# Optimization experiments

Hardware: AMD Instinct MI355X
Metric: run time of the kernel (lower is better)

## Reference

```python
import math
import jax
import jax.numpy as jnp
from jax import lax

D_MODEL = 2048
BATCH = 4
SEQ = 4096
DEPTH = 4

HEAD_DIM = 128
FOX_HEADS = 4
DIFF_HEADS = 4
DIFF_HALF = HEAD_DIM // 2
NSA_HEADS = 8
NSA_KV_HEADS = 2
CMP_BLOCK = 32
CMP_STRIDE = 16
CMP_HIDDEN = 256
SEL_BLOCK = 64
SEL_TOPK = 16
WINDOW = 512
Q_BLOCK = 128
D_FF = ((8 * D_MODEL + 3 * 256 - 1) // (3 * 256)) * 256
FOX_WIDTH = FOX_HEADS * HEAD_DIM
DIFF_WIDTH = DIFF_HEADS * HEAD_DIM
NSA_WIDTH = NSA_HEADS * HEAD_DIM
NSA_KV_WIDTH = NSA_KV_HEADS * HEAD_DIM
N_BRANCHES = 3
IN_SPLITS = (FOX_WIDTH, FOX_WIDTH, FOX_WIDTH, FOX_HEADS,
             DIFF_WIDTH, DIFF_WIDTH, DIFF_WIDTH,
             NSA_WIDTH, NSA_KV_WIDTH, NSA_KV_WIDTH, NSA_KV_WIDTH, NSA_KV_WIDTH,
             NSA_KV_WIDTH, NSA_KV_WIDTH, 3 * NSA_HEADS)
IN_COLS = sum(IN_SPLITS)
EPS = 1e-6
NEG_INF = -1e30
FORCE_SCORE = 1e4
FORGET_BIAS_CENTER = 3.0


def _rmsnorm(x, g):
    xf = x.astype(jnp.float32)
    y = xf * lax.rsqrt(jnp.mean(xf * xf, axis=-1, keepdims=True) + EPS)
    return (y * g.astype(jnp.float32)).astype(x.dtype)


def _alibi_slopes(n):
    return 2.0 ** (-8.0 * jnp.arange(1, n + 1, dtype=jnp.float32) / n)


def _split_cols(t, widths):
    out, start = [], 0
    for w in widths:
        out.append(t[..., start:start + w])
        start += w
    return out


def _heads(t, n):
    b, s, _ = t.shape
    return t.reshape(b, s, n, -1).transpose(0, 2, 1, 3)


def _merge_heads(t):
    b, n, s, d = t.shape
    return t.transpose(0, 2, 1, 3).reshape(b, s, n * d)


def _fox_attention(q, k, v, log_f):
    b, h, s, d = q.shape
    nb = s // Q_BLOCK
    scale = d ** -0.5
    cum = jnp.cumsum(log_f, axis=-1)
    kpos = jnp.arange(s)
    q_blk = q.reshape(b, h, nb, Q_BLOCK, d).transpose(2, 0, 1, 3, 4)
    c_blk = cum.reshape(b, h, nb, Q_BLOCK).transpose(2, 0, 1, 3)

    def block(args):
        i, qi, ci = args
        qpos = i * Q_BLOCK + jnp.arange(Q_BLOCK)
        sc = jnp.einsum('bhqd,bhkd->bhqk', qi, k).astype(jnp.float32) * scale
        sc = sc + ci[..., :, None] - cum[..., None, :]
        sc = jnp.where(kpos[None, :] <= qpos[:, None], sc, NEG_INF)
        p = jax.nn.softmax(sc, axis=-1).astype(v.dtype)
        return jnp.einsum('bhqk,bhkd->bhqd', p, v)

    o = lax.map(block, (jnp.arange(nb), q_blk, c_blk))
    return o.transpose(1, 2, 0, 3, 4).reshape(b, h, s, d)


def _diff_attention(q, k, v, lam, lam_init, slopes, subln):
    b, h, s, _, dh = q.shape
    d = v.shape[-1]
    nb = s // Q_BLOCK
    scale = dh ** -0.5
    kpos = jnp.arange(s)
    sl = slopes[None, :, None, None, None]
    q_blk = q.reshape(b, h, nb, Q_BLOCK, 2, dh).transpose(2, 0, 1, 3, 4, 5)

    def block(args):
        i, qi = args
        qpos = i * Q_BLOCK + jnp.arange(Q_BLOCK)
        dist = qpos[:, None] - kpos[None, :]
        sc = jnp.einsum('bhqcd,bhkcd->bhcqk', qi, k).astype(jnp.float32) * scale
        sc = jnp.where(dist >= 0, sc - sl * dist.astype(jnp.float32), NEG_INF)
        p = jax.nn.softmax(sc, axis=-1)
        a = p[:, :, 0] - lam * p[:, :, 1]
        return jnp.einsum('bhqk,bhkd->bhqd', a.astype(v.dtype), v)

    o = lax.map(block, (jnp.arange(nb), q_blk))
    o = o.transpose(1, 2, 0, 3, 4).reshape(b, h, s, d)
    return _rmsnorm(o, subln) * (1.0 - lam_init)


def _compress(kv, pos, w1, w2):
    s = kv.shape[2]
    nc = (s - CMP_BLOCK) // CMP_STRIDE + 1
    idx = jnp.arange(nc)[:, None] * CMP_STRIDE + jnp.arange(CMP_BLOCK)[None, :]
    blocks = kv[:, :, idx, :] + pos
    flat = blocks.reshape(blocks.shape[0], blocks.shape[1], nc, CMP_BLOCK * HEAD_DIM)
    return jax.nn.silu(flat @ w1) @ w2


def _nsa_attention(q, k_c, v_c, k_s, v_s, k_w, v_w, gates, slopes):
    b, h, s, d = q.shape
    g = k_s.shape[1]
    r = h // g
    nb = s // Q_BLOCK
    nc = k_c.shape[2]
    nsel = s // SEL_BLOCK
    topk = min(SEL_TOPK, nsel)
    scale = d ** -0.5
    cmp_start = jnp.arange(nc) * CMP_STRIDE
    cmp_end = cmp_start + CMP_BLOCK - 1
    sel_start = jnp.arange(nsel) * SEL_BLOCK
    overlap = ((cmp_start[:, None] < sel_start[None, :] + SEL_BLOCK)
               & (cmp_end[:, None] >= sel_start[None, :])).astype(jnp.float32)
    blk_id = jnp.arange(nsel)
    sl = slopes.reshape(g, r)[None, :, :, None, None]
    q_blk = q.reshape(b, g, r, nb, Q_BLOCK, d).transpose(3, 0, 1, 2, 4, 5)
    g_blk = gates.reshape(b, g, r, nb, Q_BLOCK, 3).transpose(3, 0, 1, 2, 4, 5)
    pad = jnp.zeros((b, g, WINDOW, d), k_w.dtype)
    kw_pad = jnp.concatenate([pad, k_w], axis=2)
    vw_pad = jnp.concatenate([pad, v_w], axis=2)
    bi = jnp.arange(b)[:, None, None, None]
    gidx = jnp.arange(g)[None, :, None, None]

    def block(args):
        i, qi, gate_i = args
        qpos = i * Q_BLOCK + jnp.arange(Q_BLOCK)
        dist_c = qpos[:, None] - cmp_end[None, :]
        valid_c = dist_c >= 0
        sc = jnp.einsum('bgrqd,bgcd->bgrqc', qi, k_c).astype(jnp.float32) * scale
        sc = jnp.where(valid_c, sc - sl * dist_c.astype(jnp.float32), NEG_INF)
        p_c = jax.nn.softmax(sc, axis=-1) * jnp.any(valid_c, axis=-1)[:, None]
        o_cmp = jnp.einsum('bgrqc,bgcd->bgrqd', p_c.astype(v_c.dtype), v_c)
        imp = jnp.einsum('bgrqc,cj->bgqj', p_c, overlap)
        cur = qpos // SEL_BLOCK
        valid_s = blk_id[None, :] <= cur[:, None]
        forced = ((blk_id[None, :] == 0) | (blk_id[None, :] == cur[:, None])
                  | (blk_id[None, :] == cur[:, None] - 1))
        imp = jnp.where(valid_s, jnp.where(forced, FORCE_SCORE, imp), -1.0)
        _, top = lax.top_k(imp, topk)
        tok = (top[..., None] * SEL_BLOCK + jnp.arange(SEL_BLOCK)).reshape(b, g, Q_BLOCK, topk * SEL_BLOCK)
        ks = k_s[bi, gidx, tok]
        vs = v_s[bi, gidx, tok]
        dist_s = (qpos[None, None, :, None] - tok)[:, :, None]
        ss = jnp.einsum('bgrqd,bgqnd->bgrqn', qi, ks).astype(jnp.float32) * scale
        ss = jnp.where(dist_s >= 0, ss - sl * dist_s.astype(jnp.float32), NEG_INF)
        o_sel = jnp.einsum('bgrqn,bgqnd->bgrqd', jax.nn.softmax(ss, axis=-1).astype(vs.dtype), vs)
        kw = lax.dynamic_slice_in_dim(kw_pad, i * Q_BLOCK, WINDOW + Q_BLOCK, axis=2)
        vw = lax.dynamic_slice_in_dim(vw_pad, i * Q_BLOCK, WINDOW + Q_BLOCK, axis=2)
        kpos = i * Q_BLOCK - WINDOW + jnp.arange(WINDOW + Q_BLOCK)
        dist_w = qpos[:, None] - kpos[None, :]
        valid_w = (dist_w >= 0) & (dist_w < WINDOW) & (kpos[None, :] >= 0)
        sw = jnp.einsum('bgrqd,bgkd->bgrqk', qi, kw).astype(jnp.float32) * scale
        sw = jnp.where(valid_w, sw - sl * dist_w.astype(jnp.float32), NEG_INF)
        o_win = jnp.einsum('bgrqk,bgkd->bgrqd', jax.nn.softmax(sw, axis=-1).astype(vw.dtype), vw)
        return gate_i[..., 0:1] * o_cmp + gate_i[..., 1:2] * o_sel + gate_i[..., 2:3] * o_win

    o = lax.map(block, (jnp.arange(nb), q_blk, g_blk))
    return o.transpose(1, 2, 3, 0, 4, 5).reshape(b, h, s, d)


def _hybrid_mixer(h, w_in, f_bias, lam_vec, subln, cmp_pos, cmp_w1, cmp_w2,
                  wb_fox, wb_diff, wb_nsa, w_gate, w_out, lam_init):
    b, s, _ = h.shape
    (fq, fk, fv, ff, dq, dk, dv, nq, nkc, nvc, nks, nvs, nkw, nvw, ng) = _split_cols(h @ w_in, IN_SPLITS)
    log_f = jax.nn.log_sigmoid(ff.astype(jnp.float32) + f_bias.astype(jnp.float32)).transpose(0, 2, 1)
    o_fox = _fox_attention(_heads(fq, FOX_HEADS), _heads(fk, FOX_HEADS), _heads(fv, FOX_HEADS), log_f)
    lv = lam_vec.astype(jnp.float32)
    lam = jnp.exp(jnp.sum(lv[0] * lv[1])) - jnp.exp(jnp.sum(lv[2] * lv[3])) + lam_init
    dq2 = dq.reshape(b, s, DIFF_HEADS, 2, DIFF_HALF).transpose(0, 2, 1, 3, 4)
    dk2 = dk.reshape(b, s, DIFF_HEADS, 2, DIFF_HALF).transpose(0, 2, 1, 3, 4)
    o_diff = _diff_attention(dq2, dk2, _heads(dv, DIFF_HEADS), lam, lam_init,
                             _alibi_slopes(DIFF_HEADS), subln)
    k_cmp = _compress(_heads(nkc, NSA_KV_HEADS), cmp_pos[0], cmp_w1[0], cmp_w2[0])
    v_cmp = _compress(_heads(nvc, NSA_KV_HEADS), cmp_pos[1], cmp_w1[1], cmp_w2[1])
    nsa_gates = jax.nn.sigmoid(ng).reshape(b, s, NSA_HEADS, 3).transpose(0, 2, 1, 3)
    o_nsa = _nsa_attention(_heads(nq, NSA_HEADS), k_cmp, v_cmp,
                           _heads(nks, NSA_KV_HEADS), _heads(nvs, NSA_KV_HEADS),
                           _heads(nkw, NSA_KV_HEADS), _heads(nvw, NSA_KV_HEADS),
                           nsa_gates, _alibi_slopes(NSA_HEADS))
    y_fox = _merge_heads(o_fox) @ wb_fox
    y_diff = _merge_heads(o_diff) @ wb_diff
    y_nsa = _merge_heads(o_nsa) @ wb_nsa
    gate = jax.nn.sigmoid(h @ w_gate).reshape(b, s, N_BRANCHES, D_MODEL)
    merged = gate[:, :, 0] * y_fox + gate[:, :, 1] * y_diff + gate[:, :, 2] * y_nsa
    return merged @ w_out


def _swiglu(h, w_up, w_down):
    gate, up = _split_cols(h @ w_up, (D_FF, D_FF))
    return (jax.nn.silu(gate) * up) @ w_down


def setup_inputs(seed: int = 0) -> dict:
    key = jax.random.key(seed)
    ks = jax.random.split(key, 16)
    L, D = DEPTH, D_MODEL

    def nrm(k, shape, scale):
        return jax.random.normal(k, shape, jnp.float32) * scale

    return {
        "x": nrm(ks[0], (BATCH, SEQ, D), 1.0),
        "w_in": nrm(ks[1], (L, D, IN_COLS), D ** -0.5),
        "fox_forget_bias": FORGET_BIAS_CENTER + nrm(ks[2], (L, FOX_HEADS), 0.5),
        "diff_lambda": nrm(ks[3], (L, 4, DIFF_HALF), 0.1),
        "diff_subln": 1.0 + nrm(ks[4], (L, HEAD_DIM), 0.05),
        "nsa_cmp_pos": nrm(ks[5], (L, 2, CMP_BLOCK, HEAD_DIM), 0.1),
        "nsa_cmp_w1": nrm(ks[6], (L, 2, CMP_BLOCK * HEAD_DIM, CMP_HIDDEN), (CMP_BLOCK * HEAD_DIM) ** -0.5),
        "nsa_cmp_w2": nrm(ks[7], (L, 2, CMP_HIDDEN, HEAD_DIM), CMP_HIDDEN ** -0.5),
        "w_branch_fox": nrm(ks[8], (L, FOX_WIDTH, D), FOX_WIDTH ** -0.5),
        "w_branch_diff": nrm(ks[9], (L, DIFF_WIDTH, D), DIFF_WIDTH ** -0.5),
        "w_branch_nsa": nrm(ks[10], (L, NSA_WIDTH, D), NSA_WIDTH ** -0.5),
        "w_gate": nrm(ks[11], (L, D, N_BRANCHES * D), D ** -0.5),
        "w_out": nrm(ks[12], (L, D, D), D ** -0.5),
        "norm_gains": 1.0 + nrm(ks[13], (L, 4, D), 0.05),
        "w_ffn_up": nrm(ks[14], (L, D, 2 * D_FF), D ** -0.5),
        "w_ffn_down": nrm(ks[15], (L, D_FF, D), D_FF ** -0.5),
    }


def reference(x, w_in, fox_forget_bias, diff_lambda, diff_subln, nsa_cmp_pos, nsa_cmp_w1, nsa_cmp_w2,
              w_branch_fox, w_branch_diff, w_branch_nsa, w_gate, w_out, norm_gains, w_ffn_up, w_ffn_down):
    for l in range(DEPTH):
        lam_init = 0.8 - 0.6 * math.exp(-0.3 * l)
# ... rest of the reference not shown
```

## Files before the change

### kernel.hip

```cpp
#include <hip/hip_runtime.h>
#include <cstdio>
#include <cstdint>
#include <cmath>

#define LAS __attribute__((address_space(3)))
typedef unsigned short bf16_t;
typedef short bf16x8 __attribute__((ext_vector_type(8)));
typedef short s16x4 __attribute__((ext_vector_type(4)));
typedef float f32x4 __attribute__((ext_vector_type(4)));
typedef float f32x16 __attribute__((ext_vector_type(16)));
typedef unsigned u32x4 __attribute__((ext_vector_type(4)));
typedef unsigned u32x2 __attribute__((ext_vector_type(2)));

constexpr int T = 16384, DM = 2048, NBATCH = 4, SEQ = 4096, NLAYER = 4;
constexpr int IN_COLS = 5660, DFF = 5632, HD = 128;
constexpr int N1 = 12032;
constexpr int NSLOT = 44;
constexpr float EPS = 1e-6f;

constexpr int SL_FQ = 0, SL_FK = 4, SL_FV = 8, SL_DQ = 12, SL_DK = 16, SL_DV = 20, SL_NQ = 24, SL_NKC = 32, SL_NVC = 34, SL_NKS = 36, SL_NVS = 38, SL_NKW = 40, SL_NVW = 42;

constexpr size_t al256(size_t x) { return (x + 255) & ~(size_t)255; }
constexpr size_t WS_CTL   = 0;
constexpr size_t CTL_BYTES = 131072;
// ... 100 lines not shown
#define PG8_WAIT_L(n) asm volatile("s_waitcnt lgkmcnt(" #n ")" ::: "memory")
#define PG8_BAR __builtin_amdgcn_s_barrier()
#define PG8_SCHED __builtin_amdgcn_sched_barrier(0)
    Unit cur, nxt; int ui = 0;
    if (!S.next(0, cur)) return;
    f32x4 acc[2][2][4][2];
#pragma unroll
    for (int a = 0; a < 2; ++a)
#pragma unroll
        for (int b = 0; b < 2; ++b)
#pragma unroll
            for (int m = 0; m < 4; ++m)
#pragma unroll
                for (int n = 0; n < 2; ++n) acc[a][b][m][n] = (f32x4){0.f, 0.f, 0.f, 0.f};
    bf16x8 At[4][2], B0[2][2], B1[2][2];
    const char* cA = (const char*)g.A + (size_t)cur.pm * tstepA + (size_t)cur.ko * 2; const char* cB = (const char*)g.Bt + (size_t)cur.pn * tstepB + (size_t)cur.ko * 2;
    PG8_STAGE(PG8_SB(0, 0), cB, voffB); PG8_STAGE(PG8_SB(0, 1), cB + hstepB, voffB); PG8_STAGE(PG8_SA(0, 0), cA, voffA); PG8_STAGE(PG8_SA(0, 1), cA + hstepA, voffA);
    if (wr == 1) PG8_BAR;
    PG8_WAIT_V(2); PG8_BAR;
    PG8_STAGE(PG8_SB(1, 0), cB + kstep, voffB); PG8_STAGE(PG8_SA(1, 0), cA + kstep, voffA); PG8_STAGE(PG8_SB(1, 1), cB + hstepB + kstep, voffB);
    PG8_WAIT_V(6); PG8_BAR;
    for (;;) {
        const bool has_next = S.next(ui + 1, nxt);
        const char* nA = has_next ? (const char*)g.A + (size_t)nxt.pm * tstepA + (size_t)nxt.ko * 2 : cA; const char* nB = has_next ? (const char*)g.Bt + (size_t)nxt.pn * tstepB + (size_t)nxt.ko * 2 : cB;
        for (int t = 0; t < nt; t += 2) {
            if constexpr (Epi::HOOK) { if (t == Epi::H1 || t == Epi::H2) E.mid(acc, cur, t, wr, wc, fr, fq); }
            const bool last = (t == nt - 2);
            const char* a1 = cA + (size_t)(t + 1) * kstep;
            const char* a2 = last ? nA : cA + (size_t)(t + 2) * kstep; const char* b2 = last ? nB : cB + (size_t)(t + 2) * kstep;
            const char* a3 = a2 + kstep; const char* b3 = b2 + kstep;
            PG8_LDB(B0, 0, 0); PG8_LDB(B1, 0, 1); PG8_SCHED; PG8_LDA(At, 0, 0); PG8_STAGE(PG8_SA(1, 1), a1 + hstepA, voffA);
            PG8_WAIT_V(8); PG8_WAIT_L(0); PG8_BAR; PG8_MMA(0, 0, At, B0); PG8_MMA(0, 1, At, B1); PG8_BAR; PG8_SCHED;
            PG8_LDA(At, 0, 1); PG8_STAGE(PG8_SB(0, 0), b2, voffB); PG8_STAGE(PG8_SB(0, 1), b2 + hstepB, voffB); PG8_STAGE(PG8_SA(0, 0), a2, voffA);
            PG8_WAIT_V(8); PG8_WAIT_L(0); PG8_BAR; PG8_MMA(1, 0, At, B0); PG8_MMA(1, 1, At, B1); PG8_BAR; PG8_SCHED;
            PG8_LDB(B0, 1, 0); PG8_LDB(B1, 1, 1); PG8_SCHED; PG8_LDA(At, 1, 0); PG8_STAGE(PG8_SA(0, 1), a2 + hstepA, voffA);
            PG8_WAIT_V(8); PG8_WAIT_L(0); PG8_BAR; PG8_MMA(0, 0, At, B0); PG8_MMA(0, 1, At, B1); PG8_BAR; PG8_SCHED;
            PG8_LDA(At, 1, 1); PG8_STAGE(PG8_SB(1, 0), b3, voffB); PG8_STAGE(PG8_SB(1, 1), b3 + hstepB, voffB); PG8_STAGE(PG8_SA(1, 0), a3, voffA);
            PG8_WAIT_V(8); PG8_WAIT_L(0); PG8_BAR; PG8_MMA(1, 0, At, B0); PG8_MMA(1, 1, At, B1); PG8_BAR; PG8_SCHED;
        }
        if (wr == 0) PG8_BAR;
        E(acc, cur, wr, wc, fr, fq);
        if (!has_next) break;
#pragma unroll
        for (int a = 0; a < 2; ++a)
#pragma unroll
            for (int b = 0; b < 2; ++b)
#pragma unroll
                for (int m = 0; m < 4; ++m)
#pragma unroll
                    for (int n = 0; n < 2; ++n) acc[a][b][m][n] = (f32x4){0.f, 0.f, 0.f, 0.f};
        cur = nxt; cA = nA; cB = nB; ++ui;
        if (wr == 1) PG8_BAR;
    }
    PG8_WAIT_V(0);
    PG8_BAR;
#undef PG8_SA
#undef PG8_SB
#undef PG8_STAGE
#undef PG8_LDA
#undef PG8_LDB
#undef PG8_MMA
#undef PG8_WAIT_V
#undef PG8_WAIT_L
#undef PG8_BAR
#undef PG8_SCHED
}

__device__ __forceinline__ u32x4 pack8(const f32x4 v0, const f32x4 v1) { u32x4 w; w.x = cvt_pk_bf16(v0[0], v0[1]); w.y = cvt_pk_bf16(v0[2], v0[3]); w.z = cvt_pk_bf16(v1[0], v1[1]); w.w = cvt_pk_bf16(v1[2], v1[3]); return w; }

struct Epi1 {
    static constexpr bool PERM = true, HOOK = false; static constexpr int H1 = -1, H2 = -1;
    bf16_t* qkv; float* logf; float* nsag; bf16_t* gates; const float* fbias; const float* rstd; unsigned* kbound;
    __device__ __forceinline__ void operator()(const Acc& acc, const Unit& u, int wr, int wc, int fr, int fq) const {
        const int row0 = u.pm * BM + wr * 64 + fr;
        if (u.pn < 22) {
#pragma unroll
            for (int ai = 0; ai < 2; ++ai)
#pragma unroll
                for (int m = 0; m < 4; ++m) { const int r = row0 + ai * HALF + m * 16, b = r >> 12, s = r & 4095;
#pragma unroll
                    for (int bj = 0; bj < 2; ++bj) { const int slot = 2 * u.pn + bj;
                        bf16_t* dst = qkv + (((size_t)(slot * 4 + b) * SEQ + s) * HD + wc * 32 + 8 * fq);
                        *(u32x4*)dst = pack8(acc[ai][bj][m][0], acc[ai][bj][m][1]); } }
            if (u.pn == 8 || u.pn == 9 || u.pn == 18 || u.pn == 20) {
                float pmx[2] = {0.f, 0.f};
#pragma unroll
                for (int ai = 0; ai < 2; ++ai)
#pragma unroll
                    for (int m = 0; m < 4; ++m) {
#pragma unroll
                        for (int bj = 0; bj < 2; ++bj) { const f32x4 v0 = acc[ai][bj][m][0], v1 = acc[ai][bj][m][1];
                            const float ss = ((v0[0] * v0[0] + v0[1] * v0[1]) + (v0[2] * v0[2] + v0[3] * v0[3])) + ((v1[0] * v1[0] + v1[1] * v1[1]) + (v1[2] * v1[2] + v1[3] * v1[3]));
                            pmx[bj] = fmaxf(pmx[bj], ss); } }
#pragma unroll
                for (int bj = 0; bj < 2; ++bj) { float v = pmx[bj]; v = fmaxf(v, SWZ_XOR(v, 1)); v = fmaxf(v, SWZ_XOR(v, 2)); v = fmaxf(v, SWZ_XOR(v, 4)); v = fmaxf(v, SWZ_XOR(v, 8));
                    const int kr = u.pn < 10 ? (2 * u.pn + bj) - 16 : (u.pn == 18 ? 16 + bj : 18 + bj);
                    if (fr == 0) atomicMax(kbound + ((kr * 4 + (row0 >> 12)) * 16 + 4 * wc + fq), __float_as_uint(v)); }
            }
        } else if (u.pn == 22) {
            if (wc == 0) {
#pragma unroll
                for (int ai = 0; ai < 2; ++ai)
#pragma unroll
                    for (int m = 0; m < 4; ++m) { const int r = row0 + ai * HALF + m * 16;
#pragma unroll
                        for (int n = 0; n < 2; ++n)
#pragma unroll
                            for (int i = 0; i < 4; ++i) { const int c = 8 * fq + 4 * n + i; const float v = acc[ai][0][m][n][i];
                                if (c < 4) { const float z = v + fbias[c]; logf[(size_t)r * 4 + c] = fminf(z, 0.f) - log1pf(expf(-fabsf(z))); }
                                else if (c < 28) nsag[(size_t)r * 24 + (c - 4)] = 1.0f / (1.0f + expf(-v)); } }
            }
        } else {
            const int pg = u.pn - 23, bidx = pg >> 3, colt = (pg & 7) * 256;
            unsigned char* gq = (unsigned char*)gates;
#pragma unroll
            for (int ai = 0; ai < 2; ++ai)
#pragma unroll
                for (int m = 0; m < 4; ++m) { const int r = row0 + ai * HALF + m * 16;
#pragma unroll
                    for (int bj = 0; bj < 2; ++bj) { const f32x4 v0 = acc[ai][bj][m][0], v1 = acc[ai][bj][m][1]; u32x2 w = {0u, 0u};
#pragma unroll
                        for (int i = 0; i < 4; ++i) {
                            w.x = __builtin_amdgcn_cvt_pk_u8_f32(fmaxf(sigmoidf_(v0[i]) * 255.f, 1.f), i, w.x); w.y = __builtin_amdgcn_cvt_pk_u8_f32(fmaxf(sigmoidf_(v1[i]) * 255.f, 1.f), i, w.y); }
                        *(u32x2*)(gq + (((size_t)bidx * T + r) * DM + colt + bj * HALF + wc * 32 + 8 * fq)) = w; } }
        }
    }
};

struct Epi2 {
    static constexpr bool PERM = true, HOOK = true; static constexpr int H1 = 8, H2 = 16;
    const bf16_t* gates; bf16_t* out;
    __device__ __forceinline__ void mid(Acc& acc, const Unit& u, int t, int wr, int wc, int fr, int fq) const {
        int row0 = u.pm * BM + wr * 64 + fr; asm volatile("" : "+v"(row0));
        const unsigned char* ga = (const unsigned char*)gates + (t == H1 ? (size_t)0 : (size_t)T * DM); const unsigned char* gb = ga + (size_t)T * DM;
        u32x2 av[2][4][2], bv[2][4][2];
#pragma unroll
        for (int ai = 0; ai < 2; ++ai)
#pragma unroll
            for (int m = 0; m < 4; ++m)
#pragma unroll
                for (int bj = 0; bj < 2; ++bj) { const size_t o = (size_t)(row0 + ai * HALF + m * 16) * DM + u.pn * BM + bj * HALF + wc * 32 + 8 * fq;
                    av[ai][m][bj] = *(const u32x2*)(ga + o); bv[ai][m][bj] = *(const u32x2*)(gb + o); }
#pragma unroll
        for (int ai = 0; ai < 2; ++ai)
#pragma unroll
            for (int m = 0; m < 4; ++m)
#pragma unroll
                for (int bj = 0; bj < 2; ++bj)
#pragma unroll
                    for (int e = 0; e < 8; ++e) { const unsigned wa = e < 4 ? av[ai][m][bj].x : av[ai][m][bj].y, wb = e < 4 ? bv[ai][m][bj].x : bv[ai][m][bj].y;
                        const float fa = (float)((wa >> (8 * (e & 3))) & 255u), fb = (float)((wb >> (8 * (e & 3))) & 255u);
                        acc[ai][bj][m][e >> 2][e & 3] *= fa * __builtin_amdgcn_rcpf(fb); }
    }
    __device__ __forceinline__ void operator()(const Acc& acc, const Unit& u, int wr, int wc, int fr, int fq) const {
        const int row0 = u.pm * BM + wr * 64 + fr; const unsigned char* g2 = (const unsigned char*)gates + (size_t)2 * T * DM;
        u32x2 gv[2][4][2];
#pragma unroll
        for (int ai = 0; ai < 2; ++ai)
#pragma unroll
            for (int m = 0; m < 4; ++m)
#pragma unroll
                for (int bj = 0; bj < 2; ++bj) gv[ai][m][bj] = *(const u32x2*)(g2 + (size_t)(row0 + ai * HALF + m * 16) * DM + u.pn * BM + bj * HALF + wc * 32 + 8 * fq);
#pragma unroll
        for (int ai = 0; ai < 2; ++ai)
#pragma unroll
            for (int m = 0; m < 4; ++m) { const int r = row0 + ai * HALF + m * 16;
#pragma unroll
                for (int bj = 0; bj < 2; ++bj) { const size_t o = (size_t)r * DM + u.pn * BM + bj * HALF + wc * 32 + 8 * fq;
                    f32x4 v0 = acc[ai][bj][m][0], v1 = acc[ai][bj][m][1];
#pragma unroll
                    for (int i = 0; i < 4; ++i) { v0[i] *= (float)((gv[ai][m][bj].x >> (8 * i)) & 255u) * (1.f / 255.f); v1[i] *= (float)((gv[ai][m][bj].y >> (8 * i)) & 255u) * (1.f / 255.f); }
                    *(u32x4*)(out + o) = pack8(v0, v1); } }
    }
};

struct BranchOrder {
    StaticOrder base;
    __host__ __device__ void init(int M, int N, int G_, int c_) { base.init(M, N, G_, c_); }
    __host__ __device__ bool next(int i, Unit& u) const { if (!base.next(i >> 2, u)) return false; u.ko = 512 * (i & 3); return true; }
// ... 172 lines not shown
__device__ __forceinline__ void softmax_step(f32x16& p0, f32x16& p1, float& m, float& l, f32x16* o, const float sc2) {
    float mx = fmaxf(p0[0], p1[0]);
#pragma unroll
    for (int i = 1; i < 16; ++i) mx = fmaxf(mx, fmaxf(p0[i], p1[i]));
    { auto rr = __builtin_amdgcn_permlane32_swap(__float_as_uint(mx), __float_as_uint(mx), false, false); mx = fmaxf(__uint_as_float(rr[0]), __uint_as_float(rr[1])); }
    constexpr float THR2 = 11.0f;
    if (!__all((mx - m) * sc2 <= THR2)) { const float mn = fmaxf(m, mx); const float alpha = __builtin_amdgcn_exp2f((m - mn) * sc2); l *= alpha;
#pragma unroll
        for (int d = 0; d < 4; ++d)
#pragma unroll
            for (int i = 0; i < 16; ++i) o[d][i] *= alpha;
        m = mn; }
    const float nm = -m * sc2;
    float ps = 0.f;
#pragma unroll
    for (int i = 0; i < 16; ++i) { p0[i] = __builtin_amdgcn_exp2f(fmaf(p0[i], sc2, nm)); p1[i] = __builtin_amdgcn_exp2f(fmaf(p1[i], sc2, nm)); ps += p0[i] + p1[i]; }
    l += ps;
}
__device__ __forceinline__ bf16x8 pfrag(const f32x16& p, int s) {
    u32x4 w; w.x = cvt_pk_bf16(p[8 * s + 0], p[8 * s + 1]); w.y = cvt_pk_bf16(p[8 * s + 2], p[8 * s + 3]); w.z = cvt_pk_bf16(p[8 * s + 4], p[8 * s + 5]); w.w = cvt_pk_bf16(p[8 * s + 6], p[8 * s + 7]);
    return *reinterpret_cast<bf16x8*>(&w);
}
__device__ __forceinline__ void pv_tile(f32x16* o, const LAS unsigned char* sb, const int* va, const f32x16& p0, const f32x16& p1) {
    bf16x8 pf[4]; pf[0] = pfrag(p0, 0); pf[1] = pfrag(p0, 1); pf[2] = pfrag(p1, 0); pf[3] = pfrag(p1, 1);
    s16x4 vl[2][4], vh[2][4];
#define PV_LOAD(d, par) do { _Pragma("unroll") for (int ks = 0; ks < 4; ++ks) { const LAS unsigned char* a_ = sb + KT + va[d] + 4096 * ks; \
        vl[par][ks] = __builtin_amdgcn_ds_read_tr16_b64_v4i16((LAS s16x4*)a_); vh[par][ks] = __builtin_amdgcn_ds_read_tr16_b64_v4i16((LAS s16x4*)(a_ + 2048)); } } while (0)
    PV_LOAD(0, 0);
#pragma unroll
    for (int d = 0; d < 4; ++d) {
        if (d + 1 < 4) PV_LOAD(d + 1, (d + 1) & 1);
#pragma unroll
        for (int ks = 0; ks < 4; ++ks) {
            const s16x4 lo = vl[d & 1][ks], hh = vh[d & 1][ks];
            const bf16x8 vf = {lo[0], lo[1], lo[2], lo[3], hh[0], hh[1], hh[2], hh[3]};
            o[d] = __builtin_amdgcn_mfma_f32_32x32x16_bf16(vf, pf[ks], o[d], 0, 0, 0);
        }
        __builtin_amdgcn_sched_barrier(0);
    }
#undef PV_LOAD
}
__device__ __forceinline__ float half_sum(float v) { auto rr = __builtin_amdgcn_permlane32_swap(__float_as_uint(v), __float_as_uint(v), false, false); return __uint_as_float(rr[0]) + __uint_as_float(rr[1]); }

__device__ __forceinline__ int queue_next(unsigned* ctr, LAS int* slot, const int wv) {
    __syncthreads();
    if (TID_OPAQUE(wv) == 0) { unsigned long long ca = (unsigned long long)ctr; asm volatile("" : "+s"(ca));
        *slot = (int)__hip_atomic_fetch_add((unsigned*)ca, 1u, __ATOMIC_RELAXED, __HIP_MEMORY_SCOPE_AGENT); }
    __syncthreads();
    return *slot;
}

template <int NSTG, bool CUM, class KF, class DJF, class BODY>
__device__ __forceinline__ void tile_loop(int NT, LAS unsigned char* lds, const bf16_t* Kg, const bf16_t* Vg, const float* cm, int tid, int wv, const KF& kf, const DJF& djf, const BODY& body) {
    const int lane = tid & 63;
    const DmaOff dof = dma_offsets(wv, lane);
#define TL_ISSUE(i, stg) do { const int i_ = (i) < NT ? (i) : NT - 1; const int k0_ = kf(i_); LAS unsigned char* sb_ = lds + (stg) * STG; dma_tile(sb_, Kg, Vg, k0_, dof, wv); \
        if (CUM) { if (wv == 0) __builtin_amdgcn_global_load_lds((const unsigned*)(cm + k0_ + lane), (LAS unsigned*)(sb_ + KT + VT), 4, 0, 0); } \
        else if (tid < 64) { const float fr_ = (float)tid, dj_ = djf(i_); *(LAS u32x4*)(sb_ + KT + VT + tid * 16) = (u32x4){cvt_pk_bf16(fr_, fr_), cvt_pk_bf16(dj_, dj_), 0u, 0u}; } } while (0)
#define TL_WAIT() do { if (NSTG == 3) asm volatile("s_waitcnt vmcnt(4) lgkmcnt(0)" ::: "memory"); else asm volatile("s_waitcnt vmcnt(0) lgkmcnt(0)" ::: "memory"); \
        __builtin_amdgcn_s_barrier(); asm volatile("" ::: "memory"); } while (0)
    TL_ISSUE(0, 0);
    if (NSTG == 3) TL_ISSUE(1, 1);
    TL_WAIT();
    if (NSTG == 3) {
        for (int t = 0; t < NT; t += 3) {
            TL_ISSUE(t + 2, 2); body(t, lds); TL_WAIT();
            if (t + 1 >= NT) break;
            TL_ISSUE(t + 3, 0); body(t + 1, lds + STG); TL_WAIT();
            if (t + 2 >= NT) break;
            TL_ISSUE(t + 4, 1); body(t + 2, lds + 2 * STG); TL_WAIT();
        }
    } else {
        for (int t = 0; t < NT; t += 2) {
            TL_ISSUE(t + 1, 1); body(t, lds); TL_WAIT();
            if (t + 1 >= NT) break;
            TL_ISSUE(t + 2, 0); body(t + 1, lds + STG); TL_WAIT();
        }
    }
    asm volatile("s_waitcnt vmcnt(0)" ::: "memory"); __builtin_amdgcn_s_barrier(); asm volatile("" ::: "memory");
#undef TL_ISSUE
#undef TL_WAIT
}

__device__ __forceinline__ void fox_item(int bh, int xb, LAS unsigned char* lds, const bf16_t* qkv, const float* cum, bf16_t* attb, const int wv) {
    const int tid = TID_OPAQUE(wv);
    const int wid = wv, lane = tid & 63, r32 = lane & 31, hi = lane >> 5;
    const int b = bh >> 2, h = bh & 3, q0 = xb * 256, qw = q0 + 32 * wid, qi = qw + r32;
    const bf16_t* Qg = qkv + ((size_t)((SL_FQ + h) * 4 + b) * SEQ) * HD; const bf16_t* Kg = qkv + ((size_t)((SL_FK + h) * 4 + b) * SEQ) * HD; const bf16_t* Vg = qkv + ((size_t)((SL_FV + h) * 4 + b) * SEQ) * HD;
    const float* cm = cum + (size_t)bh * SEQ;
    bf16x8 qf[8]; load_q(qf, Qg + (size_t)qi * HD, hi);
    bf16x8 qaug; { u32x4 w = {0u, 0u, 0u, 0u}; qaug = *reinterpret_cast<bf16x8*>(&w); }
    const int NT = 4 * (xb + 1);
    int ka[8], va[4];
#pragma unroll
    for (int s = 0; s < 8; ++s) ka[s] = kaddr(lane, 2 * s + hi);
#pragma unroll
    for (int d = 0; d < 4; ++d) va[d] = vaddr(lane, d);
    f32x16 o[4];
#pragma unroll
    for (int d = 0; d < 4; ++d)
#pragma unroll
        for (int i = 0; i < 16; ++i) o[d][i] = 0.f;
    float m = -1e30f, l = 0.f;
    constexpr float SCN = 0.08838834764831845f, SC2 = SCN * LOG2E, CINV = 1.0f / SCN;
    const float cq0 = cm[q0];
    auto kf = [&](int i) { return 64 * i; };
    auto djf = [&](int) { return 0.f; };
    auto body = [&](int t, LAS unsigned char* sb) {
        const int key0 = 64 * t;
        if (key0 <= qw + 31) {
            f32x16 p0, p1;
            qk_tile<8, false>(p0, p1, sb, ka, 0, qf, qaug);
            const LAS float* cb = (const LAS float*)(sb + KT + VT);
#pragma unroll
            for (int g = 0; g < 4; ++g) {
                const f32x4 c0 = *(const LAS f32x4*)(cb + 8 * g + 4 * hi), c1 = *(const LAS f32x4*)(cb + 32 + 8 * g + 4 * hi);
#pragma unroll
                for (int e = 0; e < 4; ++e) { const int i = 4 * g + e; p0[i] = fmaf(cq0 - c0[e], CINV, p0[i]); p1[i] = fmaf(cq0 - c1[e], CINV, p1[i]); }
            }
            if (key0 + 63 > qw) {
                asm volatile("; masked tile: keep this a real branch (rare path)");
                const int dq = qi - key0 - 4 * hi;
#pragma unroll
                for (int i = 0; i < 16; ++i) { const int c = (i & 3) + 8 * (i >> 2); p0[i] = c > dq ? NEG_INF : p0[i]; p1[i] = c + 32 > dq ? NEG_INF : p1[i]; }
            }
            softmax_step(p0, p1, m, l, o, SC2);
            pv_tile(o, sb, va, p0, p1);
        }
    };
    tile_loop<3, true>(NT, lds, Kg, Vg, cm, tid, wv, kf, djf, body);
    const float inv = 1.0f / half_sum(l);
    bf16_t* orow = attb + ((size_t)(b * SEQ + qi)) * DM + h * HD;
#pragma unroll
    for (int d = 0; d < 4; ++d)
#pragma unroll
        for (int g = 0; g < 4; ++g) { u32x2 w; w.x = cvt_pk_bf16(o[d][4 * g] * inv, o[d][4 * g + 1] * inv); w.y = cvt_pk_bf16(o[d][4 * g + 2] * inv, o[d][4 * g + 3] * inv);
            *(u32x2*)(orow + 32 * d + 8 * g + 4 * hi) = w; }
}

__device__ __forceinline__ void diff_map_step(f32x16* o, float& m, float& l, const LAS unsigned char* sb, const int* ka, int kaa, const int* va, const bf16x8* qf, const bf16x8 qaug,
                                              bool needmask, int dq  ) {
    f32x16 p0, p1;
    qk_tile<4, true>(p0, p1, sb, ka, kaa, qf, qaug);
    if (needmask) {
        asm volatile("; masked tile: keep this a real branch (rare path)");
#pragma unroll
        for (int i = 0; i < 16; ++i) { const int c = (i & 3) + 8 * (i >> 2); p0[i] = c > dq ? NEG_INF : p0[i]; p1[i] = c + 32 > dq ? NEG_INF : p1[i]; } }
    softmax_step(p0, p1, m, l, o, 0.125f * LOG2E);
    pv_tile(o, sb, va, p0, p1);
}
constexpr int L_DX = 0;
__device__ __forceinline__ void diff_item(int bh, int xb, LAS unsigned char* lds, const bf16_t* qkv, const unsigned* kbound, const float* lamv, const float* subln, float lam_init, float oml, bf16_t* attb, const int wv) {
    const int tid = TID_OPAQUE(wv);
    const int wid = wv, lane = tid & 63, r32 = lane & 31, hi = lane >> 5, rw = wid & 3, mp = wid >> 2;
    const int b = bh >> 2, h = bh & 3, q0 = xb * 128, qw = q0 + 32 * rw, qi = qw + r32;
    const bf16_t* Qg = qkv + ((size_t)((SL_DQ + h) * 4 + b) * SEQ) * HD; const bf16_t* Kg = qkv + ((size_t)((SL_DK + h) * 4 + b) * SEQ) * HD; const bf16_t* Vg = qkv + ((size_t)((SL_DV + h) * 4 + b) * SEQ) * HD;
    bf16x8 qf[4];
#pragma unroll
    for (int s = 0; s < 4; ++s) qf[s] = *(const bf16x8*)(Qg + (size_t)qi * HD + 64 * mp + 16 * s + 8 * hi);
    const float a0 = exp2f(-2.0f * (float)(h + 1)) * 8.0f;
    const bf16x8 qaug = make_qaug(a0, 64.0f * a0, hi);
    const int NTall = 2 * (xb + 1), j0 = 2 * xb;
    int ka[4], va[4]; const int kaa = r32 * 16;
#pragma unroll
    for (int s = 0; s < 4; ++s) ka[s] = kaddr(lane, 2 * s + hi + 8 * mp);
#pragma unroll
    for (int d = 0; d < 4; ++d) va[d] = vaddr(lane, d);
    int t0w;
    { float qs = 0.f;
#pragma unroll
      for (int s = 0; s < 4; ++s)
#pragma unroll
          for (int e = 0; e < 8; ++e) { const float v = bf2f((bf16_t)qf[s][e]); qs = fmaf(v, v, qs); }
      qs = wave_max(half_sum(qs));
      float ks = 0.f;
#pragma unroll
      for (int pp = 0; pp < 8; ++pp) ks += __uint_as_float(kbound[(h * 4 + b) * 16 + 8 * mp + pp]);
      const float bound = 2.0f * sqrtf(qs * ks) * 1.02f * (0.125f * LOG2E);
      const float X = (36.0f + bound) / (exp2f(-2.0f * (float)(h + 1)) * LOG2E);
      const float v = ((float)(qw - 63) - X) * (1.0f / 64.0f);
      t0w = v > 0.f ? (int)ceilf(v) : 0; if (t0w > NTall - 1) t0w = NTall - 1; }
    LAS int* t0s = (LAS int*)(lds + L_T0S);
    if (tid == 0) *t0s = NTall;
    __syncthreads();
    if (lane == 0) __hip_atomic_fetch_min(t0s, t0w, __ATOMIC_RELAXED, __HIP_MEMORY_SCOPE_WORKGROUP);
    __syncthreads();
    const int t0 = *t0s, NT = NTall - t0;
    f32x16 o[4];
#pragma unroll
    for (int d = 0; d < 4; ++d)
#pragma unroll
        for (int i = 0; i < 16; ++i) o[d][i] = 0.f;
    float m = -1e30f, l = 0.f;
    auto kf = [&](int i) { return 64 * (i + t0); };
    auto djf = [&](int i) { return (float)(i + t0 - j0); };
    auto body = [&](int ti, LAS unsigned char* sb) {
        const int t = ti + t0, key0 = 64 * t;
        if (key0 <= qw + 31 && t >= t0w) {
            const bool needmask = key0 + 63 > qw; const int dq = qi - key0 - 4 * hi;
            diff_map_step(o, m, l, sb, ka, kaa, va, qf, qaug, needmask, dq);
        }
    };
    tile_loop<3, false>(NT, lds, Kg, Vg, (const float*)nullptr, tid, wv, kf, djf, body);
    const float la = wave_sum(lamv[lane] * lamv[64 + lane]), lb = wave_sum(lamv[128 + lane] * lamv[192 + lane]);
    const float lam = expf(la) - expf(lb) + lam_init;
    LAS float* xw = (LAS float*)(lds + L_DX) + rw * 4096 + lane;
    const float inv = (mp == 0 ? 1.0f : lam) / half_sum(l);
    if (mp == 1) {
#pragma unroll
        for (int d = 0; d < 4; ++d)
#pragma unroll
            for (int i = 0; i < 16; ++i) xw[(d * 16 + i) * 64] = o[d][i] * inv;
    }
// ... 494 lines not shown
            *(u32x2*)(kvc + (size_t)row * 128 + 32 * nb + 8 * gq + 4 * hi) = w; }
        __builtin_amdgcn_sched_barrier(0);
    }
}
struct CmpOrder2 {
    int c;
    __device__ bool next(int i, pg8::Unit& u) const { if (i > 0 || c < 0 || c >= 16) return false; u.pm = c; u.pn = c >> 3; return true; }
};

__device__ __forceinline__ KParams opq_kp() { KParams k = (KParams)__builtin_amdgcn_kernarg_segment_ptr(); asm volatile("" : "+s"(k)); return k; }
#define GAS __attribute__((address_space(1)))
template <class Tp> __device__ __forceinline__ Tp* as_global(Tp* p) { return (Tp*)(GAS Tp*)p; }
#define PRM(f) (as_global(opq_kp()->f))
constexpr int CVT_NJ = 12;
constexpr int cvt_ntile(int j) { return j == 0 ? 23 * 32 : j == 1 ? 24 * 32 : j == 2 ? 8 * 8 : j == 3 ? 8 * 8 : j == 4 ? 8 * 16 : j == 5 ? 8 * 32 : j == 6 ? 44 * 32 : j == 7 ? 8 * 88 : j == 8 ? 64 : j == 9 ? 64 : 4; }
constexpr int cvt_pre(int j) { int s = 0; for (int i = 0; i < j; ++i) s += cvt_ntile(i); return s; }
constexpr int CVT_TILES = cvt_pre(CVT_NJ);
__device__ __forceinline__ void cvt_global_tile(int l, int gt, const int wv) {
    int j = 0;
#pragma unroll
    for (int i = 1; i < CVT_NJ; ++i) j += (gt >= cvt_pre(i)) ? 1 : 0;
    int pre = 0;
#pragma unroll
    for (int i = 1; i < CVT_NJ; ++i) pre = (gt >= cvt_pre(i)) ? cvt_pre(i) : pre;
    const CvtJob J = cvt_job(opq_kp(), l, j);
    cvt_tile(J, gt - pre, wv);
}
__device__ __forceinline__ void flag_wait(unsigned* flag, unsigned* bar, const int wv) {
    __syncthreads();
    if (TID_OPAQUE(wv) == 0) { XB_SPIN(xb_ld(flag) < 16u, bar); __builtin_amdgcn_fence(__ATOMIC_ACQUIRE, "agent"); asm volatile("s_waitcnt vmcnt(0)" ::: "memory"); }
    __syncthreads();
}
#define OPQ_WS() ({ GAS unsigned char* w_ = (GAS unsigned char*)(opq_kp()->ws); asm volatile("" : "+s"(w_)); w_; })
#define WSP(ty, off) ((ty*)(ws + (off)))
__global__ __launch_bounds__(512, 2) void k_mega(Params p_unused) {
    extern __shared__ __attribute__((aligned(16))) unsigned char shm[];
    LAS unsigned char* lds = (LAS unsigned char*)shm;
    const int wv = __builtin_amdgcn_readfirstlane((int)threadIdx.x >> 6), G = (int)gridDim.x, bid = (int)blockIdx.x;
    if (TID_OPAQUE(wv) == 0) *(uint4*)(shm + LDS_BARW) = make_uint4(0u, 0u, 0u, 0u);
    __syncthreads();
    XcdBarrier bar = xcd_barrier_post((unsigned*)(PRM(ws) + WS_CTL), (volatile LAS unsigned*)(lds + LDS_BARW), wv);

    for (int gt = bid; gt < CVT_TILES; gt += G) cvt_global_tile(0, gt, wv);
    for (int it = bid; it < NLAYER * 2 * 8; it += G) posb_item(PRM(cpos), PRM(cw1), PRM(ws), it, (float*)shm, wv);
    { GAS unsigned char* ws = OPQ_WS(); const int t_ = TID_OPAQUE(wv); for (int row = bid * 8 + (t_ >> 6); row < T; row += G * 8) rms_first_row(PRM(x_in), WSP(bf16_t, WS_HB), WSP(float, WS_RSTD), row, t_ & 63); }
    xcd_barrier(bar, wv);

    for (int l = 0; l < NLAYER; ++l) {
        const float lam_init = __int_as_float(__builtin_amdgcn_readfirstlane(__float_as_int(l == 0 ? 0.2f : (l == 1 ? 0.35550906759096934f : (l == 2 ? 0.4707130183435842f : 0.5560582041556406f)))));
        const float oml = __int_as_float(__builtin_amdgcn_readfirstlane(__float_as_int(l == 0 ? 0.8f : (l == 1 ? 0.64449093240903066f : (l == 2 ? 0.5292869816564158f : 0.4439417958443594f)))));
        { GAS unsigned char* ws = OPQ_WS(); const bf16_t* W = WSP(bf16_t, WS_W) + (size_t)l * LW_EL;
          pg8::Gemm g{}; g.A = WSP(bf16_t, WS_HB); g.Bt = W + OFF_W1T; g.M = T; g.N = N1; g.K = DM; g.lda = DM; g.ldb = DM;
          pg8::Epi1 e{}; e.qkv = WSP(bf16_t, WS_QKV); e.logf = WSP(float, WS_LOGF); e.nsag = WSP(float, WS_NSAG); e.gates = WSP(bf16_t, WS_GATES); e.fbias = PRM(fbias) + l * 4; e.rstd = WSP(float, WS_RSTD); e.kbound = (unsigned*)(ws + WS_CTL + CTL_KB) + l * 256;
          int bq = bid; asm volatile("" : "+s"(bq)); pg8::StaticOrder S; S.init(g.M, g.N, G, bq);
          pg8::gemm_phase<pg8::Epi1, pg8::StaticOrder>(lds, g, S, e, wv); }
        if (l + 1 < NLAYER && bid >= (64 * 47) % G) { GAS unsigned char* ws = OPQ_WS(); unsigned* ctr = (unsigned*)(ws + WS_CTL + 16384) + 64 * ((l * 4 + 3) * 8); LAS int* slot = (LAS int*)(lds + att::L_SLOT);
          const int it = att::queue_next(ctr, slot, wv);
          if (it * 8 < CVT_TILES) {
#pragma unroll 1
              for (int u = 0; u < 8; ++u) { const int gt = it * 8 + u; if (gt < CVT_TILES) cvt_global_tile(l + 1, gt, wv); } }
          __syncthreads(); }
        xcd_barrier(bar, wv);
        { GAS unsigned char* ws = OPQ_WS(); const bf16_t* W = WSP(bf16_t, WS_W) + (size_t)l * LW_EL;
          int bq = bid; asm volatile("" : "+s"(bq));
          pg8::Gemm g{}; g.A = WSP(bf16_t, WS_QKV) + (size_t)SL_NKC * 4 * SEQ * HD; g.Bt = W + OFF_WC1; g.M = 4096; g.N = 512; g.K = 4096; g.lda = 2048; g.ldb = 4096;
          pg8::EpiC1 e{}; e.h1 = WSP(bf16_t, WS_H1); e.posb = WSP(float, WS_POSB) + l * 512;
          CmpOrder2 S; S.c = bq;
          pg8::gemm_phase<pg8::EpiC1, CmpOrder2>(lds, g, S, e, wv);
          if (bq < 16) { asm volatile("s_waitcnt vmcnt(0)" ::: "memory"); __syncthreads();
              cmp2_panel(bq, WSP(bf16_t, WS_H1), W + OFF_WC2, WSP(bf16_t, WS_KVC), wv); }
          else if (bq < 32) cumsum_item(bq - 16, WSP(float, WS_LOGF), WSP(float, WS_CUM), (float*)shm, wv);
          if (bq < 32) {
              asm volatile("s_waitcnt vmcnt(0)" ::: "memory"); __syncthreads();
              if (TID_OPAQUE(wv) == 0) { __builtin_amdgcn_fence(__ATOMIC_RELEASE, "agent"); xb_add((unsigned*)(ws + WS_CTL + 49152) + 64 * (l * 2 + (bq >> 4)), 1u); } } }
        { GAS unsigned char* ws = OPQ_WS(); LAS int* slot = (LAS int*)(lds + att::L_SLOT); const int myx = (int)(xb_xcc_id() & 7u);
          for (int dx = 0; dx < 8; ++dx) { const int x = (myx + dx) & 7; unsigned* ctr = (unsigned*)(ws + WS_CTL + 16384) + 64 * ((l * 4 + 1) * 8 + x);
            for (;;) { const int it = att::queue_next(ctr, slot, wv); if (it >= 32) break;
              att::diff_item((x >> 1) * 4 + 2 + (x & 1), 31 - it, lds, WSP(bf16_t, WS_QKV), (const unsigned*)(ws + WS_CTL + CTL_KB) + l * 256, PRM(dlam) + l * 256, PRM(subln) + l * 128, lam_init, oml, WSP(bf16_t, WS_ATT), wv); } }
          __syncthreads(); }
        { GAS unsigned char* ws = OPQ_WS(); LAS int* slot = (LAS int*)(lds + att::L_SLOT); const int myx = (int)(xb_xcc_id() & 7u);
          flag_wait((unsigned*)(ws + WS_CTL + 49152) + 64 * (l * 2 + 1), (unsigned*)(ws + WS_CTL), wv);
          for (int dx = 0; dx < 8; ++dx) { const int x = (myx + dx) & 7; unsigned* ctr = (unsigned*)(ws + WS_CTL + 16384) + 64 * ((l * 4 + 0) * 8 + x);
            for (;;) { const int it = att::queue_next(ctr, slot, wv); if (it >= 32) break;
              att::fox_item(2 * x + (it & 1), 15 - (it >> 1), lds, WSP(bf16_t, WS_QKV), WSP(float, WS_CUM), WSP(bf16_t, WS_ATT), wv); } }
          __syncthreads(); }
        { GAS unsigned char* ws = OPQ_WS(); LAS int* slot = (LAS int*)(lds + att::L_SLOT); const int myx = (int)(xb_xcc_id() & 7u);
          flag_wait((unsigned*)(ws + WS_CTL + 49152) + 64 * (l * 2 + 0), (unsigned*)(ws + WS_CTL), wv);
          for (int dx = 0; dx < 8; ++dx) { const int x = (myx + dx) & 7; unsigned* ctr = (unsigned*)(ws + WS_CTL + 16384) + 64 * ((l * 4 + 2) * 8 + x);
            for (;;) { const int it = att::queue_next(ctr, slot, wv); if (it >= 64) break;
              att::nsa_item(x, 63 - it, lds, WSP(bf16_t, WS_QKV), WSP(bf16_t, WS_KVC), WSP(float, WS_NSAG), (const unsigned*)(ws + WS_CTL + CTL_KB) + l * 256, WSP(bf16_t, WS_ATT), wv); } }
          __syncthreads(); }
        { GAS unsigned char* ws = OPQ_WS(); LAS int* slot = (LAS int*)(lds + att::L_SLOT); const int myx = (int)(xb_xcc_id() & 7u);
          for (int dx = 0; dx < 8; ++dx) { const int x = (myx + dx) & 7; unsigned* ctr = (unsigned*)(ws + WS_CTL + 53248) + 64 * (l * 8 + x);
            for (;;) { const int it = att::queue_next(ctr, slot, wv); if (it >= 32) break;
              att::diff_item((x >> 1) * 4 + (x & 1), 31 - it, lds, WSP(bf16_t, WS_QKV), (const unsigned*)(ws + WS_CTL + CTL_KB) + l * 256, PRM(dlam) + l * 256, PRM(subln) + l * 128, lam_init, oml, WSP(bf16_t, WS_ATT), wv); } }
          __syncthreads(); }
        if (l + 1 < NLAYER) { GAS unsigned char* ws = OPQ_WS(); unsigned* ctr = (unsigned*)(ws + WS_CTL + 16384) + 64 * ((l * 4 + 3) * 8); LAS int* slot = (LAS int*)(lds + att::L_SLOT);
          for (;;) { const int it = att::queue_next(ctr, slot, wv); if (it * 8 >= CVT_TILES) break;
#pragma unroll 1
              for (int u = 0; u < 8; ++u) { const int gt = it * 8 + u; if (gt < CVT_TILES) cvt_global_tile(l + 1, gt, wv); } }
          __syncthreads(); }
        xcd_barrier(bar, wv);
        { GAS unsigned char* ws = OPQ_WS(); const bf16_t* W = WSP(bf16_t, WS_W) + (size_t)l * LW_EL;
          pg8::Gemm g{}; g.A = WSP(bf16_t, WS_ATT); g.Bt = W + OFF_WBT; g.M = T; g.N = DM; g.K = DM; g.lda = DM; g.ldb = DM;
          pg8::Epi2 e{}; e.gates = WSP(bf16_t, WS_GATES); e.out = WSP(bf16_t, WS_MRG);
          int bq = bid; asm volatile("" : "+s"(bq)); pg8::StaticOrder S; S.init(g.M, g.N, G, bq);
          pg8::gemm_phase<pg8::Epi2, pg8::StaticOrder>(lds, g, S, e, wv); }
        xcd_barrier(bar, wv);
        { GAS unsigned char* ws = OPQ_WS(); const bf16_t* W = WSP(bf16_t, WS_W) + (size_t)l * LW_EL;
          pg8::Gemm g{}; g.A = WSP(bf16_t, WS_MRG); g.Bt = W + OFF_WOT; g.M = T; g.N = DM; g.K = DM; g.lda = DM; g.ldb = DM;
          pg8::EpiBf16P e{}; e.C = WSP(bf16_t, WS_Y); e.ldc = DM;
          int bq = bid; asm volatile("" : "+s"(bq)); pg8::StaticOrder S; S.init(g.M, g.N, G, bq);
          pg8::gemm_phase<pg8::EpiBf16P, pg8::StaticOrder>(lds, g, S, e, wv); }
        xcd_barrier(bar, wv);
        { GAS unsigned char* ws = OPQ_WS(); const float* gl = PRM(gains) + (size_t)l * 4 * DM; const int t_ = TID_OPAQUE(wv);
          for (int row = bid * 8 + (t_ >> 6); row < T; row += G * 8) rms_post_row(l == 0 ? PRM(x_in) : (const float*)nullptr, WSP(bf16_t, WS_Y), gl + DM, WSP(bf16_t, WS_HB), WSP(float, WS_RSTD), (float*)nullptr, row, t_ & 63); }
        xcd_barrier(bar, wv);
        { GAS unsigned char* ws = OPQ_WS(); const bf16_t* W = WSP(bf16_t, WS_W) + (size_t)l * LW_EL;
          pg8::Gemm g{}; g.A = WSP(bf16_t, WS_HB); g.Bt = W + OFF_WUP; g.M = T; g.N = 2 * DFF; g.K = DM; g.lda = DM; g.ldb = DM;
          pg8::EpiSwiGLU e{}; e.hid = WSP(bf16_t, WS_HID); e.rstd = WSP(float, WS_RSTD);
          int bq = bid; asm volatile("" : "+s"(bq)); pg8::StaticOrder S; S.init(g.M, g.N, G, bq);
          pg8::gemm_phase<pg8::EpiSwiGLU, pg8::StaticOrder>(lds, g, S, e, wv); }
        xcd_barrier(bar, wv);
        { GAS unsigned char* ws = OPQ_WS(); const bf16_t* W = WSP(bf16_t, WS_W) + (size_t)l * LW_EL;
          pg8::Gemm g{}; g.A = WSP(bf16_t, WS_HID); g.Bt = W + OFF_WDN; g.M = T; g.N = DM; g.K = DFF; g.lda = DFF; g.ldb = DFF;
          pg8::EpiBf16P e{}; e.C = WSP(bf16_t, WS_Y); e.ldc = DM;
          int bq = bid; asm volatile("" : "+s"(bq)); pg8::StaticOrder S; S.init(g.M, g.N, G, bq);
          pg8::gemm_phase<pg8::EpiBf16P, pg8::StaticOrder>(lds, g, S, e, wv); }
        xcd_barrier(bar, wv);
        { GAS unsigned char* ws = OPQ_WS(); const float* gl = PRM(gains) + (size_t)l * 4 * DM; const int t_ = TID_OPAQUE(wv);
          for (int row = bid * 8 + (t_ >> 6); row < T; row += G * 8) rms_post_row((const float*)nullptr, WSP(bf16_t, WS_Y), gl + 3 * DM, WSP(bf16_t, WS_HB), WSP(float, WS_RSTD), l + 1 < NLAYER ? (float*)nullptr : PRM(xo), row, t_ & 63); }
        if (l + 1 < NLAYER) xcd_barrier(bar, wv);
    }
}

extern "C" void kernel_launch(void* const* d_in, const int* in_sizes, int n_in, void* d_out, int out_size, void* d_ws, size_t ws_size, hipStream_t stream) {
    static int grid = 0;
    if (grid == 0) {
        if (n_in != 16 || ws_size < WS_END) { fprintf(stderr, "kernel_launch: bad arguments n_in %d ws %zu need %zu\n", n_in, ws_size, (size_t)WS_END); grid = -1; return; }
        int dev = 0, cus = 0, per_cu = 0;
        if (hipGetDevice(&dev) != hipSuccess || hipDeviceGetAttribute(&cus, hipDeviceAttributeMultiprocessorCount, dev) != hipSuccess) { grid = -1; return; }
        if (hipFuncSetAttribute((const void*)k_mega, hipFuncAttributeMaxDynamicSharedMemorySize, LDS_TOTAL) != hipSuccess) { fprintf(stderr, "kernel_launch: hipFuncSetAttribute failed\n"); grid = -1; return; }
        if (hipOccupancyMaxActiveBlocksPerMultiprocessor(&per_cu, (const void*)k_mega, 512, LDS_TOTAL) != hipSuccess || per_cu < 1) { fprintf(stderr, "kernel_launch: occupancy query says %d\n", per_cu); }
        (void)hipGetLastError();
        grid = cus > 0 ? cus : 256;
    }
    if (grid < 0) return;
    if (hipMemsetAsync((char*)d_ws + WS_CTL, 0, CTL_BYTES, stream) != hipSuccess) return;
    Params p{};
    p.x_in = (const float*)d_in[0]; p.w_in = (const float*)d_in[1]; p.fbias = (const float*)d_in[2]; p.dlam = (const float*)d_in[3]; p.subln = (const float*)d_in[4];
    p.cpos = (const float*)d_in[5]; p.cw1 = (const float*)d_in[6]; p.cw2 = (const float*)d_in[7]; p.wbf = (const float*)d_in[8]; p.wbd = (const float*)d_in[9];
    p.wbn = (const float*)d_in[10]; p.wgate = (const float*)d_in[11]; p.wout = (const float*)d_in[12]; p.gains = (const float*)d_in[13]; p.wup = (const float*)d_in[14];
    p.wdn = (const float*)d_in[15]; p.xo = (float*)d_out; p.ws = (unsigned char*)d_ws;
    hipLaunchKernelGGL(k_mega, dim3(grid), dim3(512), LDS_TOTAL, stream, p);
}
```

Baseline: 9.668 ms.

## Skip FoX key tiles whose forget-gate decay bounds their contribution below threshold

The QKV GEMM epilogue now also records per-head max squared norms of the FoX keys. Each FoX work item combines these with its query norms and the cumulative log-forget values into a score bound. Leading key tiles that cannot contribute above a 2^-36 relative weight are skipped, and the tile loop starts at the first useful tile for the workgroup. This removes most of the causal FoX attention work for long sequences, at the cost of a slightly approximate result, extra atomics in the epilogue, and two workgroup barriers per item.

```diff
diff --git a/kernel.hip b/kernel.hip
--- a/kernel.hip
+++ b/kernel.hip
@@ -206,7 +206,7 @@
                     for (int bj = 0; bj < 2; ++bj) { const int slot = 2 * u.pn + bj;
                         bf16_t* dst = qkv + (((size_t)(slot * 4 + b) * SEQ + s) * HD + wc * 32 + 8 * fq);
                         *(u32x4*)dst = pack8(acc[ai][bj][m][0], acc[ai][bj][m][1]); } }
-            if (u.pn == 8 || u.pn == 9 || u.pn == 18 || u.pn == 20) {
+            if (u.pn == 2 || u.pn == 3 || u.pn == 8 || u.pn == 9 || u.pn == 18 || u.pn == 20) {
                 float pmx[2] = {0.f, 0.f};
 #pragma unroll
                 for (int ai = 0; ai < 2; ++ai)
@@ -218,7 +218,7 @@
                             pmx[bj] = fmaxf(pmx[bj], ss); } }
 #pragma unroll
                 for (int bj = 0; bj < 2; ++bj) { float v = pmx[bj]; v = fmaxf(v, SWZ_XOR(v, 1)); v = fmaxf(v, SWZ_XOR(v, 2)); v = fmaxf(v, SWZ_XOR(v, 4)); v = fmaxf(v, SWZ_XOR(v, 8));
-                    const int kr = u.pn < 10 ? (2 * u.pn + bj) - 16 : (u.pn == 18 ? 16 + bj : 18 + bj);
+                    const int kr = u.pn < 4 ? 32 + (2 * u.pn + bj) - 4 : (u.pn < 10 ? (2 * u.pn + bj) - 16 : (u.pn == 18 ? 16 + bj : 18 + bj));
                     if (fr == 0) atomicMax(kbound + ((kr * 4 + (row0 >> 12)) * 16 + 4 * wc + fq), __float_as_uint(v)); }
             }
         } else if (u.pn == 22) {
@@ -557,7 +557,7 @@
 #undef TL_WAIT
 }
 
-__device__ __forceinline__ void fox_item(int bh, int xb, LAS unsigned char* lds, const bf16_t* qkv, const float* cum, bf16_t* attb, const int wv) {
+__device__ __forceinline__ void fox_item(int bh, int xb, LAS unsigned char* lds, const bf16_t* qkv, const float* cum, const unsigned* kbound, bf16_t* attb, const int wv) {
     const int tid = TID_OPAQUE(wv);
     const int wid = wv, lane = tid & 63, r32 = lane & 31, hi = lane >> 5;
     const int b = bh >> 2, h = bh & 3, q0 = xb * 256, qw = q0 + 32 * wid, qi = qw + r32;
@@ -579,11 +579,33 @@
     float m = -1e30f, l = 0.f;
     constexpr float SCN = 0.08838834764831845f, SC2 = SCN * LOG2E, CINV = 1.0f / SCN;
     const float cq0 = cm[q0];
-    auto kf = [&](int i) { return 64 * i; };
+    int t0w;
+    { float qs = 0.f;
+#pragma unroll
+      for (int s = 0; s < 8; ++s)
+#pragma unroll
+          for (int e = 0; e < 8; ++e) { const float v = bf2f((bf16_t)qf[s][e]); qs = fmaf(v, v, qs); }
+      qs = wave_max(half_sum(qs));
+      const unsigned* kb = kbound + 2048 + (h * 4 + b) * 16;
+      float ks = 0.f;
+#pragma unroll
+      for (int pp = 0; pp < 16; ++pp) ks += __uint_as_float(kb[pp]);
+      const float bound = 2.0f * 1.02f * (0.08838834764831845f * LOG2E) * sqrtf(qs * ks);
+      const float ce = lane < NT ? cm[64 * lane + 63] : cm[qw];
+      const bool useful = (cm[qw] - ce) * LOG2E + bound >= -36.0f || lane >= NT - 1;
+      const unsigned long long bl = __ballot(useful);
+      t0w = (int)__builtin_ctzll(bl); if (t0w > NT - 1) t0w = NT - 1; }
+    LAS int* t0s = (LAS int*)(lds + L_T0S);
+    if (tid == 0) *t0s = NT;
+    __syncthreads();
+    if (lane == 0) __hip_atomic_fetch_min(t0s, t0w, __ATOMIC_RELAXED, __HIP_MEMORY_SCOPE_WORKGROUP);
+    __syncthreads();
+    const int t0 = *t0s;
+    auto kf = [&](int i) { return 64 * (i + t0); };
     auto djf = [&](int) { return 0.f; };
-    auto body = [&](int t, LAS unsigned char* sb) {
-        const int key0 = 64 * t;
-        if (key0 <= qw + 31) {
+    auto body = [&](int ti, LAS unsigned char* sb) {
+        const int t = ti + t0, key0 = 64 * t;
+        if (key0 <= qw + 31 && t >= t0w) {
             f32x16 p0, p1;
             qk_tile<8, false>(p0, p1, sb, ka, 0, qf, qaug);
             const LAS float* cb = (const LAS float*)(sb + KT + VT);
@@ -603,7 +625,7 @@
             pv_tile(o, sb, va, p0, p1);
         }
     };
-    tile_loop<3, true>(NT, lds, Kg, Vg, cm, tid, wv, kf, djf, body);
+    tile_loop<3, true>(NT - t0, lds, Kg, Vg, cm, tid, wv, kf, djf, body);
     const float inv = 1.0f / half_sum(l);
     bf16_t* orow = attb + ((size_t)(b * SEQ + qi)) * DM + h * HD;
 #pragma unroll
@@ -1264,7 +1286,7 @@
           flag_wait((unsigned*)(ws + WS_CTL + 49152) + 64 * (l * 2 + 1), (unsigned*)(ws + WS_CTL), wv);
           for (int dx = 0; dx < 8; ++dx) { const int x = (myx + dx) & 7; unsigned* ctr = (unsigned*)(ws + WS_CTL + 16384) + 64 * ((l * 4 + 0) * 8 + x);
             for (;;) { const int it = att::queue_next(ctr, slot, wv); if (it >= 32) break;
-              att::fox_item(2 * x + (it & 1), 15 - (it >> 1), lds, WSP(bf16_t, WS_QKV), WSP(float, WS_CUM), WSP(bf16_t, WS_ATT), wv); } }
+              att::fox_item(2 * x + (it & 1), 15 - (it >> 1), lds, WSP(bf16_t, WS_QKV), WSP(float, WS_CUM), (const unsigned*)(ws + WS_CTL + CTL_KB) + l * 256, WSP(bf16_t, WS_ATT), wv); } }
           __syncthreads(); }
         { GAS unsigned char* ws = OPQ_WS(); LAS int* slot = (LAS int*)(lds + att::L_SLOT); const int myx = (int)(xb_xcc_id() & 7u);
           flag_wait((unsigned*)(ws + WS_CTL + 49152) + 64 * (l * 2 + 0), (unsigned*)(ws + WS_CTL), wv);
```

Result: no change. 9.571 ms, median of 2 (-1.0%).
